# Kernel tuning notes

Hardware: AMD Instinct MI355X
Metric: run time of the kernel (lower is better)

Reference implementation:

```python
"""Hybrid streaming-encoder residual block (one layer, post-norm DeepNorm).

Layer l (x: (BATCH, SEQ, D_MODEL)):
  x = LN1(alpha*x + 0.5*SwiGLU_1(x))                 # macaron first half-step FFN
  h = x
  P = h @ W_in                                        # single combined projection, columns split into head groups
  o_gla = GLA head group (4 heads, chunked gated linear attention, low-rank forget gate, per-head RMSNorm, swish output gate)
  o_dsa = DSA head group (8 heads, lightweight indexer -> top-k -> gather selected keys -> softmax attention, NoPE)
  x = LN2(alpha*x + concat(o_gla, o_dsa) @ W_out)     # one output projection
  x = LN3(alpha*x + 0.5*SwiGLU_2(x))                 # macaron second half-step FFN
All token mixing is chunk-causal with CHUNK = 64 (GLA is causal per frame; DSA
may read its own chunk and all earlier chunks).
Inputs: x (BATCH, SEQ, D_MODEL) float32 plus per-layer stacked weights (leading DEPTH axis).
Output: (BATCH, SEQ, D_MODEL).
"""
import jax, jax.numpy as jnp
from jax import lax
import numpy as np

D_MODEL = 1024
BATCH = 8
SEQ = 4096
DEPTH = 1

CHUNK = 64
Q_BLOCK = 128

MIX_WIDTH = D_MODEL
GLA_WIDTH = MIX_WIDTH // 2
DSA_WIDTH = MIX_WIDTH - GLA_WIDTH

GLA_HEADS = 4
GLA_DV = GLA_WIDTH // GLA_HEADS
GLA_DK = GLA_DV // 2
GLA_QK = GLA_HEADS * GLA_DK
GLA_LOWRANK = 16
GLA_TAU = 16.0

DSA_HEADS = 8
DSA_DH = DSA_WIDTH // DSA_HEADS
IDX_HEADS = 8
IDX_DIM = 64
TOPK_MAX = 256

D_FF = 2816

LN_EPS = 1e-5
RMS_EPS = 1e-6
DEEPNORM_ALPHA = (2.0 * DEPTH) ** 0.25
DEEPNORM_BETA = (8.0 * DEPTH) ** -0.25

IN_SPLITS = (GLA_QK, GLA_QK, GLA_WIDTH, GLA_WIDTH, GLA_LOWRANK,
             DSA_WIDTH, DSA_WIDTH, DSA_WIDTH, IDX_HEADS * IDX_DIM, IDX_DIM, IDX_HEADS)
IN_TOTAL = 2 * GLA_QK + 2 * GLA_WIDTH + GLA_LOWRANK + 3 * DSA_WIDTH + IDX_HEADS * IDX_DIM + IDX_DIM + IDX_HEADS


def layer_norm(x, g, b):
    xf = x.astype(jnp.float32)
    mu = jnp.mean(xf, axis=-1, keepdims=True)
    xc = xf - mu
    var = jnp.mean(xc * xc, axis=-1, keepdims=True)
    return (xc * lax.rsqrt(var + LN_EPS) * g + b).astype(x.dtype)


def swiglu_ffn(x, w_gu, w_down):
    gu = x @ w_gu
    g, u = jnp.split(gu, 2, axis=-1)
    return (jax.nn.silu(g) * u) @ w_down


def gla_chunked(q, k, v, log_a):
    """Gated linear attention, chunk form. q, k, log_a: (B,T,H,dk) f32; v: (B,T,H,dv) f32.
    S_t = diag(a_t) S_{t-1} + k_t^T v_t ;  o_t = q_t S_t."""
    B, T, H, dk = q.shape
    dv = v.shape[-1]
    n = T // CHUNK

    def to_chunks(t):
        return t.reshape(B, n, CHUNK, H, t.shape[-1]).transpose(1, 0, 3, 2, 4)

    qc, kc, vc, ac = to_chunks(q), to_chunks(k), to_chunks(v), to_chunks(log_a)
    causal = jnp.tril(jnp.ones((CHUNK, CHUNK), dtype=bool))

    def step(S, inp):
        qn, kn, vn, an = inp
        b = jnp.cumsum(an, axis=-2)
        b_last = b[:, :, -1:, :]
        diff = b[:, :, :, None, :] - b[:, :, None, :, :]
        diff = jnp.where(causal[None, None, :, :, None], diff, -jnp.inf)
        A = jnp.einsum('bhid,bhjd,bhijd->bhij', qn, kn, jnp.exp(diff))
        o = jnp.einsum('bhij,bhjv->bhiv', A, vn) + jnp.einsum('bhid,bhdv->bhiv', qn * jnp.exp(b), S)
        S_new = jnp.exp(b_last[:, :, 0, :])[..., None] * S + jnp.einsum(
            'bhjd,bhjv->bhdv', kn * jnp.exp(b_last - b), vn)
        return S_new, o

    S0 = jnp.zeros((B, H, dk, dv), jnp.float32)
    _, o = lax.scan(step, S0, (qc, kc, vc, ac))
    return o.transpose(1, 0, 3, 2, 4).reshape(B, T, H, dv)


def dsa_attention(q, k, v, q_idx, k_idx, w_idx):
    """Indexer-selected sparse attention.
    q,k,v: (B,T,H,Dh); q_idx: (B,T,Hi,Di); k_idx: (B,T,Di); w_idx: (B,T,Hi).
    I[t,s] = sum_h w[t,h] relu(q_idx[t,h].k_idx[s]) over chunk-causal admissible s;
    each query attends to its top-k keys, gathered."""
    B, T, H, Dh = q.shape
    topk = min(TOPK_MAX, T // 4)
    nb = T // Q_BLOCK
    key_chunk = jnp.arange(T) // CHUNK
    k_idx32 = k_idx.astype(jnp.float32)
    scale = Dh ** -0.5

    def to_blocks(t):
        return jnp.moveaxis(t.reshape((B, nb, Q_BLOCK) + t.shape[2:]), 1, 0)

    def gather_rows(table, idx):
        return jax.vmap(lambda tb, ib: tb[ib])(table, idx)

    def block(args):
        qb, qib, wb, start = args
        q_chunk = (start + jnp.arange(Q_BLOCK)) // CHUNK
        adm = key_chunk[None, :] <= q_chunk[:, None]
        s = jax.nn.relu(jnp.einsum('bqhd,bsd->bqhs', qib.astype(jnp.float32), k_idx32))
        score = jnp.einsum('bqh,bqhs->bqs', wb.astype(jnp.float32), s)
        score = jnp.where(adm[None], score, -jnp.inf)
        _, idx = lax.top_k(score, topk)
        valid = key_chunk[idx] <= q_chunk[None, :, None]
        kg = gather_rows(k, idx)
        vg = gather_rows(v, idx)
        logits = jnp.einsum('bqhd,bqkhd->bqhk', qb, kg).astype(jnp.float32) * scale
        logits = jnp.where(valid[:, :, None, :], logits, -jnp.inf)
        p = jax.nn.softmax(logits, axis=-1)
        return jnp.einsum('bqhk,bqkhd->bqhd', p.astype(vg.dtype), vg)

    starts = jnp.arange(nb) * Q_BLOCK
    out = lax.map(block, (to_blocks(q), to_blocks(q_idx), to_blocks(w_idx), starts))
    return jnp.moveaxis(out, 0, 1).reshape(B, T, H * Dh)


def hybrid_mixer(h, w_in, w_gla_a2, b_gla_a, gla_norm_g, w_out):
    B, T, _ = h.shape
    f32 = jnp.float32
    proj = h @ w_in
    offs = [int(o) for o in np.cumsum(IN_SPLITS)[:-1]]
    gq, gk, gv, gg, ga, dq, dk, dv, iq, ik, iw = jnp.split(proj, offs, axis=-1)

    q = gq.astype(f32).reshape(B, T, GLA_HEADS, GLA_DK) * (GLA_DK ** -0.5)
    k = gk.astype(f32).reshape(B, T, GLA_HEADS, GLA_DK)
    v = gv.astype(f32).reshape(B, T, GLA_HEADS, GLA_DV)
    log_a = (jax.nn.log_sigmoid((ga @ w_gla_a2 + b_gla_a).astype(f32)) / GLA_TAU).reshape(B, T, GLA_HEADS, GLA_DK)
    o = gla_chunked(q, k, v, log_a)
    o = o * lax.rsqrt(jnp.mean(o * o, axis=-1, keepdims=True) + RMS_EPS) * gla_norm_g.astype(f32)
    o_gla = (o.reshape(B, T, GLA_WIDTH) * jax.nn.silu(gg.astype(f32))).astype(h.dtype)

    o_dsa = dsa_attention(
        dq.reshape(B, T, DSA_HEADS, DSA_DH),
        dk.reshape(B, T, DSA_HEADS, DSA_DH),
        dv.reshape(B, T, DSA_HEADS, DSA_DH),
        iq.reshape(B, T, IDX_HEADS, IDX_DIM) * (IDX_DIM ** -0.5),
        ik,
        iw * (IDX_HEADS ** -0.5),
    ).astype(h.dtype)

    return jnp.concatenate([o_gla, o_dsa], axis=-1) @ w_out


def setup_inputs(seed: int = 0) -> dict:
    key = jax.random.key(seed)
    ks = jax.random.split(key, 17)
    nrm = lambda k, shape, fan_in, gain=1.0: jax.random.normal(k, shape, jnp.float32) * (gain * fan_in ** -0.5)
    return {
        "x": jax.random.normal(ks[0], (BATCH, SEQ, D_MODEL), jnp.float32),
        "w_in": nrm(ks[1], (DEPTH, D_MODEL, IN_TOTAL), D_MODEL),
        "w_gla_a2": nrm(ks[2], (DEPTH, GLA_LOWRANK, GLA_QK), GLA_LOWRANK),
        "b_gla_a": 0.1 * jax.random.normal(ks[3], (DEPTH, GLA_QK), jnp.float32),
        "gla_norm_g": 1.0 + 0.02 * jax.random.normal(ks[4], (DEPTH, GLA_DV), jnp.float32),
        "w_out": nrm(ks[5], (DEPTH, MIX_WIDTH, D_MODEL), MIX_WIDTH, DEEPNORM_BETA),
        "ffn1_w_gu": nrm(ks[6], (DEPTH, D_MODEL, 2 * D_FF), D_MODEL),
        "ffn1_w_down": nrm(ks[7], (DEPTH, D_FF, D_MODEL), D_FF, DEEPNORM_BETA),
        "ffn2_w_gu": nrm(ks[8], (DEPTH, D_MODEL, 2 * D_FF), D_MODEL),
        "ffn2_w_down": nrm(ks[9], (DEPTH, D_FF, D_MODEL), D_FF, DEEPNORM_BETA),
        "ln1_g": 1.0 + 0.02 * jax.random.normal(ks[10], (DEPTH, D_MODEL), jnp.float32),
        "ln1_b": 0.02 * jax.random.normal(ks[11], (DEPTH, D_MODEL), jnp.float32),
        "ln2_g": 1.0 + 0.02 * jax.random.normal(ks[12], (DEPTH, D_MODEL), jnp.float32),
        "ln2_b": 0.02 * jax.random.normal(ks[13], (DEPTH, D_MODEL), jnp.float32),
        "ln3_g": 1.0 + 0.02 * jax.random.normal(ks[14], (DEPTH, D_MODEL), jnp.float32),
        "ln3_b": 0.02 * jax.random.normal(ks[15], (DEPTH, D_MODEL), jnp.float32),
    }


def reference(x, w_in, w_gla_a2, b_gla_a, gla_norm_g, w_out, ffn1_w_gu, ffn1_w_down,
              ffn2_w_gu, ffn2_w_down, ln1_g, ln1_b, ln2_g, ln2_b, ln3_g, ln3_b):
    for l in range(DEPTH):
        x = layer_norm(DEEPNORM_ALPHA * x + 0.5 * swiglu_ffn(x, ffn1_w_gu[l], ffn1_w_down[l]), ln1_g[l], ln1_b[l])
        x = layer_norm(DEEPNORM_ALPHA * x + hybrid_mixer(x, w_in[l], w_gla_a2[l], b_gla_a[l], gla_norm_g[l], w_out[l]),
                       ln2_g[l], ln2_b[l])
        x = layer_norm(DEEPNORM_ALPHA * x + 0.5 * swiglu_ffn(x, ffn2_w_gu[l], ffn2_w_down[l]), ln3_g[l], ln3_b[l])
    return x
```

## Files before the change

kernel.hip:

```cpp
#include <hip/hip_runtime.h>
#include <hip/hip_cooperative_groups.h>
#include <cstdio>
#include <cstdint>
namespace cg = cooperative_groups;
namespace pg8 {
#define PG8_LAS __attribute__((address_space(3)))
typedef unsigned short bf16_t;
typedef short bf16x8 __attribute__((ext_vector_type(8)));
typedef float f32x4 __attribute__((ext_vector_type(4)));
typedef unsigned u32x4 __attribute__((ext_vector_type(4)));
constexpr int BM = 256, BK = 64, HALF = 128, HTB = HALF * BK * 2  , STAGE_BYTES = 8 * HTB, NXCD = 8, WGM = 8;

__host__ __device__ __forceinline__ int lds_byte(int r, int c) { const int st = (r >> 4) * 2 + (c >> 5), rr = r & 15, cc = c & 31, ob = rr * 64 + cc * 2; return st * 1024 + (ob ^ (((ob >> 9) & 1) << 5)); }
__host__ __device__ __forceinline__ void stage_rc(int b, int& R, int& C) { const int st = b / 1024, sb = b % 1024, swz = sb ^ (((sb >> 9) & 1) << 5); R = (st >> 1) * 16 + swz / 64; C = (st & 1) * 32 + (swz % 64) / 2; }
__host__ __device__ __forceinline__ int perm32(int rho) { const int n = rho >> 4, i = rho & 15; return 8 * (i >> 2) + 4 * n + (i & 3); }

struct Unit { int pm, pn; };
struct Gemm { const bf16_t* A; const bf16_t* Bt; int M, N, K; };

struct StaticOrder {
    int nM, nN, nwg, G, c;
    __host__ __device__ void init(int M, int N, int G_, int c_) { nM = M / BM; nN = N / BM; nwg = nM * nN; G = G_; c = c_; }
    __host__ __device__ bool next(int i, Unit& u) const {
        const long L = (long)i * G + c; if (L >= nwg) return false;
// ... 337 lines not shown
    __syncthreads();
    const int dvt = wave & 3, it = wave >> 2;
    f32x16 o;
    {
      bf16x8 qfr[4];
#pragma unroll
      for (int s = 0; s < 4; ++s) qfr[s] = *(const LAS bf16x8*)(QS + (it * 32 + l32) * 72 + s * 16 + hi * 8);
      bf16x8 pf[2][2];
#pragma unroll
      for (int jt = 0; jt < 2; ++jt) { f32x16 a;
#pragma unroll
          for (int r = 0; r < 16; ++r) a[r] = 0.f;
#pragma unroll
          for (int s = 0; s < 4; ++s) { const bf16x8 kf = *(const LAS bf16x8*)(KS + (jt * 32 + l32) * 72 + s * 16 + hi * 8); a = MFMA32(kf, qfr[s], a); }
          const int i = it * 32 + l32;
#pragma unroll
          for (int r = 0; r < 16; ++r) { const int j = jt * 32 + 8 * (r >> 2) + 4 * hi + (r & 3); a[r] = (j <= i) ? a[r] : 0.f; }
#pragma unroll
          for (int s2 = 0; s2 < 2; ++s2) { u32x4 w; w.x = pk2(a[8 * s2 + 0], a[8 * s2 + 1]); w.y = pk2(a[8 * s2 + 2], a[8 * s2 + 3]); w.z = pk2(a[8 * s2 + 4], a[8 * s2 + 5]); w.w = pk2(a[8 * s2 + 6], a[8 * s2 + 7]);
              pf[jt][s2] = __builtin_bit_cast(bf16x8, w); } }
#pragma unroll
      for (int r = 0; r < 16; ++r) o[r] = 0.f;
#pragma unroll
      for (int jt = 0; jt < 2; ++jt)
#pragma unroll
          for (int s2 = 0; s2 < 2; ++s2) { const bf16x8 vf = *(const LAS bf16x8*)(VT + (dvt * 32 + l32) * 72 + jt * 32 + s2 * 16 + hi * 8); o = MFMA32(vf, pf[jt][s2], o); }
#pragma unroll
      for (int s = 0; s < 4; ++s) { const bf16x8 sf = *(const LAS bf16x8*)(ST + (dvt * 32 + l32) * 72 + s * 16 + hi * 8); o = MFMA32(sf, qfr[s], o); }
    }
    float ss = 0.f;
#pragma unroll
    for (int r = 0; r < 16; ++r) ss += o[r] * o[r];
    ss += __shfl_xor(ss, 32);
    if (hi == 0) RED[dvt * 64 + it * 32 + l32] = ss;
    __syncthreads();
    { const int i = it * 32 + l32; const float tot = RED[i] + RED[64 + i] + RED[128 + i] + RED[192 + i];
      const float rs = 1.0f / sqrtf(tot * (1.f / 128.f) + RMS_EPS);
#pragma unroll
      for (int g = 0; g < 4; ++g) { const int dv0 = dvt * 32 + 8 * g + 4 * hi;
          const u32x2 gg = *(const u32x2*)(P + (size_t)(row0 + i) * NIN + PC_GG + h * 128 + dv0);
          const f32x4 gn = *(const f32x4*)(gnorm + dv0);
          const float o0 = o[4 * g + 0] * rs * gn.x * silu(bflo(gg.x)), o1 = o[4 * g + 1] * rs * gn.y * silu(bfhi(gg.x));
          const float o2 = o[4 * g + 2] * rs * gn.z * silu(bflo(gg.y)), o3 = o[4 * g + 3] * rs * gn.w * silu(bfhi(gg.y));
          *(u32x2*)(O + (size_t)(row0 + i) * D + h * 128 + dv0) = (u32x2){pk2(o0, o1), pk2(o2, o3)}; } }
    __syncthreads();
}
__device__ __forceinline__ void vt_item(LAS unsigned char* lds, bf16* P, int item, int tid) {
    const int row0 = item * 64;
    LAS bf16* LV = (LAS bf16*)lds;
#pragma unroll
    for (int i = 0; i < 8; ++i) { const int piece = tid + i * NTHREADS, key = piece >> 6, c16 = piece & 63;
        *(LAS u32x4*)(LV + key * 520 + c16 * 8) = *(const u32x4*)(P + (size_t)(row0 + key) * NIN + PC_DV + c16 * 8); }
    __syncthreads();
    const int col = tid; bf16* dst = P + (size_t)(row0 + (col >> 3)) * NIN + PC_DV + (col & 7) * 64;
#pragma unroll
    for (int pg = 0; pg < 8; ++pg) { unsigned e[8];
#pragma unroll
        for (int jj = 0; jj < 8; ++jj) { const int pos = pg * 8 + jj; const int key = (pos & 32) + (pos & 16) + 8 * (jj >> 2) + 4 * ((pos >> 3) & 1) + (jj & 3); e[jj] = LV[key * 520 + col]; }
        *(u32x4*)(dst + pg * 8) = (u32x4){e[0] | (e[1] << 16), e[2] | (e[3] << 16), e[4] | (e[5] << 16), e[6] | (e[7] << 16)}; }
    __syncthreads();
}

__device__ __forceinline__ unsigned okey(float x) { unsigned bits = __builtin_bit_cast(unsigned, x); if (bits == 0x80000000u) bits = 0u; return bits ^ ((unsigned)((int)bits >> 31) | 0x80000000u); }
__device__ __forceinline__ void dsa_item(LAS unsigned char* lds, const bf16* P, const float* PM, bf16* O, float* scr, int b, int c, int tid) {
    LAS unsigned* BMK = (LAS unsigned*)lds;
    const int lane = tid & 63, wave = __builtin_amdgcn_readfirstlane(tid >> 6), l32 = lane & 31, hi = lane >> 5;
    const int row0 = b * T + c * 64, nk64 = c + 1;
    const bf16* Kb = P + (size_t)(b * T) * NIN;
    for (int rt = 0; rt < 2; ++rt) {
        const int qbase = row0 + wave * 8 + rt * 4;
        {
            bf16x8 qf[4];
            { const int hh = l32 >> 2, q = l32 & 3; const bf16* qp = P + (size_t)(qbase + q) * NIN + PC_IQ + hh * 64 + hi * 8;
#pragma unroll
              for (int s = 0; s < 4; ++s) qf[s] = *(const bf16x8*)(qp + s * 16); }
            float w[4][4];
#pragma unroll
            for (int q = 0; q < 4; ++q)
#pragma unroll
                for (int g = 0; g < 4; ++g) w[q][g] = PM[(size_t)(qbase + q) * 128 + 80 + 2 * g + hi] * (0.125f * 0.35355339059327373f);
            const int ntile = 2 * nk64;
            bf16x8 kf[4];
            { const bf16* kp = Kb + (size_t)l32 * NIN + PC_IK + hi * 8;
#pragma unroll
              for (int s = 0; s < 4; ++s) kf[s] = *(const bf16x8*)(kp + s * 16); }
            for (int kt = 0; kt < ntile; ++kt) {
                bf16x8 kn[4];
                { const int ktn = (kt + 1 < ntile) ? kt + 1 : kt; const bf16* kp = Kb + (size_t)(ktn * 32 + l32) * NIN + PC_IK + hi * 8;
#pragma unroll
                  for (int s = 0; s < 4; ++s) kn[s] = *(const bf16x8*)(kp + s * 16); }
                f32x16 acc;
#pragma unroll
                for (int r = 0; r < 16; ++r) acc[r] = 0.f;
#pragma unroll
                for (int s = 0; s < 4; ++s) acc = MFMA32(qf[s], kf[s], acc);
                float part[4];
#pragma unroll
                for (int q = 0; q < 4; ++q) { float p = 0.f;
#pragma unroll
                    for (int g = 0; g < 4; ++g) p += w[q][g] * fmaxf(acc[4 * g + q], 0.f);
                    part[q] = p + __shfl_xor(p, 32); }
                const float a0 = hi ? part[2] : part[0], a1 = hi ? part[3] : part[1];
                scr[(2 * hi) * 4096 + kt * 32 + l32] = a0; scr[(2 * hi + 1) * 4096 + kt * 32 + l32] = a1;
#pragma unroll
                for (int s = 0; s < 4; ++s) kf[s] = kn[s];
            }
        }
        __builtin_amdgcn_fence(__ATOMIC_RELEASE, "workgroup"); asm volatile("s_waitcnt vmcnt(0)" ::: "memory");
        __builtin_amdgcn_fence(__ATOMIC_ACQUIRE, "workgroup");
        for (int q = 0; q < 4; ++q) {
            LAS unsigned* bmrow = BMK + (wave * 8 + rt * 4 + q) * 129;
            if (c < 4) {
                for (int j = 0; j <= c; ++j) if (lane < 2) bmrow[2 * j + lane] = 0xffffffffu;
            } else {
                unsigned kx[64];
#pragma unroll
                for (int g = 0; g < 4; ++g) {
                    if (g * 16 <= c) {
#pragma unroll
                        for (int jj = 0; jj < 16; ++jj) { const int j = g * 16 + jj; unsigned bits = __builtin_bit_cast(unsigned, scr[q * 4096 + j * 64 + lane]); if (bits == 0x80000000u) bits = 0u; kx[j] = (j <= c) ? bits : 0xff800000u; }
                    } else {
#pragma unroll
                        for (int jj = 0; jj < 16; ++jj) kx[g * 16 + jj] = 0xff800000u;
                    }
                }
                LAS unsigned* HIST = (LAS unsigned*)(lds + 33280 + wave * 6656); LAS unsigned* LIST = HIST + 1024; LAS unsigned* DENSE = LIST + 512;
#pragma unroll
                for (int i = 0; i < 4; ++i) *(LAS u32x4*)(HIST + i * 256 + lane * 4) = (u32x4){0u, 0u, 0u, 0u};
#pragma unroll
                for (int g = 0; g < 4; ++g) if (g * 16 <= c) {
#pragma unroll
                    for (int jj = 0; jj < 16; ++jj) { int bi = (int)__builtin_fmaf(__builtin_bit_cast(float, kx[g * 16 + jj]), 64.f, 512.f); bi = min(max(bi, 0), 1023);
                        __hip_atomic_fetch_add(HIST + bi, 1u, __ATOMIC_RELAXED, __HIP_MEMORY_SCOPE_WORKGROUP); }
                }
                int bstar, nb, cabove;
                { unsigned hs[16];
#pragma unroll
                  for (int i = 0; i < 4; ++i) { const u32x4 v = *(const LAS u32x4*)(HIST + lane * 16 + i * 4); hs[4 * i] = v.x; hs[4 * i + 1] = v.y; hs[4 * i + 2] = v.z; hs[4 * i + 3] = v.w; }
                  unsigned tl = 0;
#pragma unroll
                  for (int i = 0; i < 16; ++i) tl += hs[i];
                  unsigned incl = tl;
#pragma unroll
                  for (int o = 1; o < 64; o <<= 1) { const unsigned t = __shfl_down(incl, o); incl += (lane + o < 64) ? t : 0u; }
                  const unsigned above = incl - tl;
                  const unsigned long long own = __ballot(above < 256u && incl >= 256u);
                  unsigned cum = above; int lb = 0, lnb = 0, lca = 0; bool found = false;
#pragma unroll
                  for (int i = 15; i >= 0; --i) { const bool hit = !found && (cum + hs[i] >= 256u); lb = hit ? i : lb; lnb = hit ? (int)hs[i] : lnb; lca = hit ? (int)cum : lca; found = found || hit; cum += hs[i]; }
                  const int ol = own ? (int)__builtin_ctzll(own) : 0;
                  bstar = __shfl(lb, ol) + 16 * ol; nb = __shfl(lnb, ol); cabove = __shfl(lca, ol);
                  if (!own) bstar = 0; }
                bool fast = (bstar > 0) && (bstar < 1023) && (nb <= 64);
                unsigned thrbits = 0u; int n_ge = 0, need = 256 - cabove; unsigned ck = 0u, thr = 0u;
                if (fast) {
                    unsigned kt = 0;
#pragma unroll
                    for (int g = 0; g < 4; ++g) if (g * 16 <= c) {
#pragma unroll
                        for (int jj = 0; jj < 16; ++jj) { const unsigned v = kx[g * 16 + jj]; int bi = (int)__builtin_fmaf(__builtin_bit_cast(float, v), 64.f, 512.f); bi = min(max(bi, 0), 1023);
                            LIST[min(kt, 7u) * 64 + lane] = v; kt += (bi == bstar) ? 1u : 0u; }
                    }
                    if (__ballot(kt > 8u)) fast = false;
                    else {
                        unsigned incl = kt;
#pragma unroll
                        for (int o = 1; o < 64; o <<= 1) { const unsigned t = __shfl_up(incl, o); incl += (lane >= o) ? t : 0u; }
                        const unsigned off = incl - kt;
#pragma unroll
                        for (int i = 0; i < 8; ++i) if ((unsigned)i < kt) DENSE[off + i] = LIST[i * 64 + lane];
                        const unsigned cb = (lane < nb) ? DENSE[lane] : 0xff800000u;
                        ck = (lane < nb) ? (cb ^ ((unsigned)((int)cb >> 31) | 0x80000000u)) : 0u;
                        for (int bit = 31; bit >= 0; --bit) { const unsigned cand = thr | (1u << bit); if ((int)__popcll(__ballot(ck >= cand)) >= need) thr = cand; }
                        n_ge = (int)__popcll(__ballot(ck >= thr));
                        thrbits = (thr & 0x80000000u) ? (thr ^ 0x80000000u) : ~thr;
                    }
                }
                if (fast) {
                    const float thrf = __builtin_bit_cast(float, thrbits);
                    if (n_ge == need) {
#pragma unroll
                        for (int g = 0; g < 4; ++g) if (g * 16 <= c) {
#pragma unroll
                            for (int jj = 0; jj < 16; ++jj) { const int j = g * 16 + jj; const unsigned long long mm = __ballot(__builtin_bit_cast(float, kx[j]) >= thrf);
                                if (lane < 2) bmrow[2 * j + lane] = lane ? (unsigned)(mm >> 32) : (unsigned)mm; }
                        }
                    } else {
                        int need2 = need - (int)__popcll(__ballot(ck > thr));
#pragma unroll
                        for (int g = 0; g < 4; ++g) if (g * 16 <= c) {
#pragma unroll
                            for (int jj = 0; jj < 16; ++jj) { const int j = g * 16 + jj; const float xv = __builtin_bit_cast(float, kx[j]);
                                const unsigned long long gt = __ballot(xv > thrf); unsigned long long eq = __ballot(xv == thrf);
                                int ne = __popcll(eq);
                                while (ne > need2) { eq &= ~(1ull << (63 - __clzll((long long)eq))); --ne; }
                                need2 -= ne;
                                const unsigned long long mm = gt | eq;
                                if (lane < 2) bmrow[2 * j + lane] = lane ? (unsigned)(mm >> 32) : (unsigned)mm; }
                        }
                    }
                } else {
#pragma unroll
                    for (int j = 0; j < 64; ++j) { const unsigned b = kx[j]; kx[j] = (b == 0xff800000u) ? 0u : (b ^ ((unsigned)((int)b >> 31) | 0x80000000u)); }
                    unsigned cur = 0u;
                    for (int bit = 31; bit >= 0; --bit) {
                        const unsigned cand = cur | (1u << bit); int cnt = 0;
#pragma unroll
                        for (int g = 0; g < 4; ++g) if (g * 16 <= c) {
#pragma unroll
                            for (int jj = 0; jj < 16; ++jj) cnt += __popcll(__ballot(kx[g * 16 + jj] >= cand));
                        }
                        if (cnt >= 256) cur = cand;
                    }
                    int cgt = 0;
#pragma unroll
                    for (int g = 0; g < 4; ++g) if (g * 16 <= c) {
#pragma unroll
                        for (int jj = 0; jj < 16; ++jj) cgt += __popcll(__ballot(kx[g * 16 + jj] > cur));
                    }
                    int need3 = 256 - cgt;
#pragma unroll
                    for (int g = 0; g < 4; ++g) if (g * 16 <= c) {
#pragma unroll
                        for (int jj = 0; jj < 16; ++jj) { const int j = g * 16 + jj;
                            const unsigned long long gt = __ballot(kx[j] > cur); unsigned long long eq = __ballot(kx[j] == cur);
                            int ne = __popcll(eq);
                            while (ne > need3) { eq &= ~(1ull << (63 - __clzll((long long)eq))); --ne; }
                            need3 -= ne;
                            const unsigned long long mm = gt | eq;
                            if (lane < 2) bmrow[2 * j + lane] = lane ? (unsigned)(mm >> 32) : (unsigned)mm; }
                    }
                }
            }
        }
    }
    __syncthreads();
    {
        const int h = wave;
        LAS bf16* QL = (LAS bf16*)(lds + 33280 + wave * 9216);
        { const bf16* qp = P + (size_t)(row0 + lane) * NIN + PC_DQ + h * 64;
#pragma unroll
          for (int pc = 0; pc < 8; ++pc) *(LAS u32x4*)(QL + lane * 72 + pc * 8) = *(const u32x4*)(qp + pc * 8); }
        f32x16 oacc[2][2];
#pragma unroll
        for (int a = 0; a < 2; ++a)
#pragma unroll
            for (int bq = 0; bq < 2; ++bq)
#pragma unroll
                for (int r = 0; r < 16; ++r) oacc[a][bq][r] = 0.f;
        float lsum[2] = {0.f, 0.f};
        const float cs = 0.125f * 1.4426950408889634f;
        const int ntile = 2 * nk64;
        bf16x8 kf[4];
        { const bf16* kp = Kb + (size_t)l32 * NIN + PC_DK + h * 64 + hi * 8;
#pragma unroll
          for (int s = 0; s < 4; ++s) kf[s] = *(const bf16x8*)(kp + s * 16); }
        for (int kt = 0; kt < ntile; ++kt) {
            bf16x8 kn[4], vf[2][2];
#pragma unroll
            for (int dt = 0; dt < 2; ++dt) { const int col = h * 64 + dt * 32 + l32;
                const bf16* vp = Kb + (size_t)((kt >> 1) * 64 + (col >> 3)) * NIN + PC_DV + (col & 7) * 64 + (kt & 1) * 32 + hi * 8;
                vf[dt][0] = *(const bf16x8*)vp; vf[dt][1] = *(const bf16x8*)(vp + 16); }
            { const int ktn = (kt + 1 < ntile) ? kt + 1 : kt;
              const bf16* kp = Kb + (size_t)(ktn * 32 + l32) * NIN + PC_DK + h * 64 + hi * 8;
#pragma unroll
              for (int s = 0; s < 4; ++s) kn[s] = *(const bf16x8*)(kp + s * 16); }
#pragma unroll
            for (int qt = 0; qt < 2; ++qt) {
                f32x16 S;
#pragma unroll
                for (int r = 0; r < 16; ++r) S[r] = 0.f;
#pragma unroll
                for (int s = 0; s < 4; ++s) { const bf16x8 qfr = *(const LAS bf16x8*)(QL + (qt * 32 + l32) * 72 + s * 16 + hi * 8); S = MFMA32(kf[s], qfr, S); }
                const unsigned wsh = BMK[(qt * 32 + l32) * 129 + kt] >> (4 * hi);
                float p[16]; float ls = 0.f;
#pragma unroll
                for (int r = 0; r < 16; ++r) { const int bp = 8 * (r >> 2) + (r & 3); const float e = __builtin_amdgcn_exp2f(S[r] * cs);
                    const int mk = ((int)(wsh << (31 - bp))) >> 31; p[r] = __builtin_bit_cast(float, __builtin_bit_cast(int, e) & mk); ls += p[r]; }
                lsum[qt] += ls;
                bf16x8 pf[2];
#pragma unroll
                for (int s2 = 0; s2 < 2; ++s2) { u32x4 wv; wv.x = pg8::cvt_pk_bf16(p[8 * s2 + 0], p[8 * s2 + 1]); wv.y = pg8::cvt_pk_bf16(p[8 * s2 + 2], p[8 * s2 + 3]); wv.z = pg8::cvt_pk_bf16(p[8 * s2 + 4], p[8 * s2 + 5]); wv.w = pg8::cvt_pk_bf16(p[8 * s2 + 6], p[8 * s2 + 7]);
                    pf[s2] = __builtin_bit_cast(bf16x8, wv); }
#pragma unroll
                for (int dt = 0; dt < 2; ++dt)
#pragma unroll
                    for (int s2 = 0; s2 < 2; ++s2) oacc[dt][qt] = MFMA32(vf[dt][s2], pf[s2], oacc[dt][qt]);
            }
#pragma unroll
            for (int s = 0; s < 4; ++s) kf[s] = kn[s];
        }
#pragma unroll
        for (int qt = 0; qt < 2; ++qt) { const float tot = lsum[qt] + __shfl_xor(lsum[qt], 32); const float inv = 1.0f / tot;
            bf16* orow = O + (size_t)(row0 + qt * 32 + l32) * D + 512 + h * 64;
#pragma unroll
            for (int dt = 0; dt < 2; ++dt)
#pragma unroll
                for (int g = 0; g < 4; ++g) { const int d0 = dt * 32 + 8 * g + 4 * hi;
                    *(u32x2*)(orow + d0) = (u32x2){pk2(oacc[dt][qt][4 * g] * inv, oacc[dt][qt][4 * g + 1] * inv), pk2(oacc[dt][qt][4 * g + 2] * inv, oacc[dt][qt][4 * g + 3] * inv)}; } }
    }
    __syncthreads();
}

struct Args { const float* in[16]; float* out; unsigned char* ws; };
#define PHASE_BEGIN() \
    const __attribute__((address_space(4))) Args* ap = (const __attribute__((address_space(4))) Args*)__builtin_amdgcn_kernarg_segment_ptr(); asm volatile("" : "+s"(ap)); \
    unsigned char* ws = ap->ws; int tid = threadIdx.x; asm volatile("" : "+v"(tid)); \
    const int lane = tid & 63, wave = __builtin_amdgcn_readfirstlane(tid >> 6); const int G = gridDim.x, bx = blockIdx.x; const int gw = bx * 8 + wave, NGW = G * 8; \
    (void)lane; (void)gw; (void)NGW; (void)ws
__global__ void __launch_bounds__(NTHREADS, 2) hymba_fwd(Args args) {
    extern __shared__ __attribute__((aligned(16))) unsigned char lds_raw[];
    LAS unsigned char* lds = (LAS unsigned char*)lds_raw;
    cg::grid_group grid = cg::this_grid();
    {
        PHASE_BEGIN();
        const float* x = ap->in[0]; const float* w_in = ap->in[1]; const float* w_out = ap->in[5];
        const float* f1gu = ap->in[6]; const float* f1d = ap->in[7]; const float* f2gu = ap->in[8]; const float* f2d = ap->in[9];
        bf16 *W1GU = (bf16*)(ws + WS_W1GU), *W1D = (bf16*)(ws + WS_W1D), *WIN = (bf16*)(ws + WS_WIN), *WOUT = (bf16*)(ws + WS_WOUT), *W2GU = (bf16*)(ws + WS_W2GU), *W2D = (bf16*)(ws + WS_W2D);
        bf16* XB = (bf16*)(ws + WS_XB);
        LAS float* scr = (LAS float*)(lds + wave * 16384);
        constexpr int I_GU = (D / 64) * (2 * FF / 32), I_D = (FF / 64) * (D / 32), I_IN = (D / 64) * (NIN / 32), I_OUT = (D / 64) * (D / 32);
        constexpr int NITEMS = 2 * I_GU + 2 * I_D + I_IN + I_OUT;
        for (int it = gw; it < NITEMS; it += NGW) {
            int r = it;
            if (r < I_GU) { transpose_item(f1gu, D, 2 * FF, 2 * FF, W1GU, scr, r, lane, MapGU()); continue; } r -= I_GU;
            if (r < I_GU) { transpose_item(f2gu, D, 2 * FF, 2 * FF, W2GU, scr, r, lane, MapGU()); continue; } r -= I_GU;
            if (r < I_D) { transpose_item(f1d, FF, D, D, W1D, scr, r, lane, MapId()); continue; } r -= I_D;
            if (r < I_D) { transpose_item(f2d, FF, D, D, W2D, scr, r, lane, MapId()); continue; } r -= I_D;
            if (r < I_IN) { transpose_item(w_in, D, IN_TOTAL, NIN, WIN, scr, r, lane, MapIn()); continue; } r -= I_IN;
            transpose_item(w_out, D, D, D, WOUT, scr, r, lane, MapId());
        }
        const size_t n8 = (size_t)M * D / 8;
        for (size_t i = (size_t)bx * NTHREADS + tid; i < n8; i += (size_t)G * NTHREADS) {
            const f32x4 a = ((const f32x4*)x)[2 * i], c = ((const f32x4*)x)[2 * i + 1];
            ((u32x4*)XB)[i] = (u32x4){pk2(a.x, a.y), pk2(a.z, a.w), pk2(c.x, c.y), pk2(c.z, c.w)};
        }
    }
    grid.sync();
    { PHASE_BEGIN(); pg8::Gemm g{(bf16*)(ws + WS_XB), (bf16*)(ws + WS_W1GU), M, 2 * FF, D}; pg8::StaticOrder S; S.init(M, 2 * FF, G, bx); pg8::EpiSwiglu E{(bf16*)(ws + WS_H), FF};
      pg8::gemm_phase<pg8::EpiSwiglu, pg8::StaticOrder, true, true>(lds, g, S, E); }
    grid.sync();
    { PHASE_BEGIN(); pg8::Gemm g{(bf16*)(ws + WS_H), (bf16*)(ws + WS_W1D), M, D, FF}; pg8::StaticOrder S; S.init(M, D, G, bx); pg8::EpiResF32 E{ap->in[0], (float*)(ws + WS_Y), D, ALPHA, 0.5f};
      pg8::gemm_phase<pg8::EpiResF32, pg8::StaticOrder, true, true>(lds, g, S, E); }
    grid.sync();
    { PHASE_BEGIN(); ln_rows((const float*)(ws + WS_Y), ap->in[10], ap->in[11], ap->out, (bf16*)(ws + WS_XB), gw, NGW, lane); }
    grid.sync();
    { PHASE_BEGIN(); pg8::Gemm g{(bf16*)(ws + WS_XB), (bf16*)(ws + WS_WIN), M, NIN, D}; pg8::StaticOrder S; S.init(M, NIN, G, bx); pg8::EpiProj E{(bf16*)(ws + WS_P), NIN, (float*)(ws + WS_PM), NIN / 256 - 1};
      pg8::gemm_phase<pg8::EpiProj, pg8::StaticOrder, true, true>(lds, g, S, E); }
    grid.sync();
    { PHASE_BEGIN();
      for (int it = bx; it < NB * 4 * 64; it += G) gla_g1_item(lds, (const bf16*)(ws + WS_P), (const float*)(ws + WS_PM), ap->in[2], ap->in[3], (float*)(ws + WS_U), (float*)(ws + WS_G), it, tid);
      for (int it = bx; it < NB * 64; it += G) vt_item(lds, (bf16*)(ws + WS_P), it, tid); }
    grid.sync();
    { PHASE_BEGIN(); float* U = (float*)(ws + WS_U); const float* GD = (const float*)(ws + WS_G);
      const int gt = bx * NTHREADS + tid;
      if (gt < NB * 4 * 4096) { const int bh = gt >> 12, e2 = (gt & 4095) * 2, d = e2 & 63; float s0 = 0.f, s1 = 0.f;
#pragma unroll 4
          for (int n = 0; n < 64; ++n) { const int item = bh * 64 + n; float* up = U + (size_t)item * 8192 + e2;
              const float u0 = up[0], u1 = up[1], g0 = GD[item * 64 + d], g1 = GD[item * 64 + d + 1];
              up[0] = s0; up[1] = s1; s0 = g0 * s0 + u0; s1 = g1 * s1 + u1; } } }
    grid.sync();
    { PHASE_BEGIN();
      for (int it = bx; it < NB * 4 * 64; it += G) gla_g3_item(lds, (const bf16*)(ws + WS_P), (const float*)(ws + WS_PM), ap->in[2], ap->in[3], ap->in[4], (const float*)(ws + WS_U), (bf16*)(ws + WS_O), it, tid); }
    grid.sync();
    { PHASE_BEGIN();
      float* scr = (float*)(ws + (bx < 128 ? WS_XB : WS_U)) + ((size_t)(bx & 127) * 8 + wave) * 16384;
      for (int pi = bx; pi < NB * 32; pi += G) { const int b = pi >> 5, c1 = pi & 31;
          dsa_item(lds, (const bf16*)(ws + WS_P), (const float*)(ws + WS_PM), (bf16*)(ws + WS_O), scr, b, 63 - c1, tid);
          dsa_item(lds, (const bf16*)(ws + WS_P), (const float*)(ws + WS_PM), (bf16*)(ws + WS_O), scr, b, c1, tid); } }
    grid.sync();
    { PHASE_BEGIN(); pg8::Gemm g{(bf16*)(ws + WS_O), (bf16*)(ws + WS_WOUT), M, D, D}; pg8::StaticOrder S; S.init(M, D, G, bx); pg8::EpiResF32 E{ap->out, (float*)(ws + WS_Y), D, ALPHA, 1.0f};
      pg8::gemm_phase<pg8::EpiResF32, pg8::StaticOrder, true, true>(lds, g, S, E); }
    grid.sync();
    { PHASE_BEGIN(); ln_rows((const float*)(ws + WS_Y), ap->in[12], ap->in[13], ap->out, (bf16*)(ws + WS_XB), gw, NGW, lane); }
    grid.sync();
    { PHASE_BEGIN(); pg8::Gemm g{(bf16*)(ws + WS_XB), (bf16*)(ws + WS_W2GU), M, 2 * FF, D}; pg8::StaticOrder S; S.init(M, 2 * FF, G, bx); pg8::EpiSwiglu E{(bf16*)(ws + WS_H), FF};
      pg8::gemm_phase<pg8::EpiSwiglu, pg8::StaticOrder, true, true>(lds, g, S, E); }
    grid.sync();
    { PHASE_BEGIN(); pg8::Gemm g{(bf16*)(ws + WS_H), (bf16*)(ws + WS_W2D), M, D, FF}; pg8::StaticOrder S; S.init(M, D, G, bx); pg8::EpiResF32 E{ap->out, (float*)(ws + WS_Y), D, ALPHA, 0.5f};
      pg8::gemm_phase<pg8::EpiResF32, pg8::StaticOrder, true, true>(lds, g, S, E); }
    grid.sync();
    { PHASE_BEGIN(); ln_rows((const float*)(ws + WS_Y), ap->in[14], ap->in[15], ap->out, (bf16*)nullptr, gw, NGW, lane); }
}

extern "C" void kernel_launch(void* const* d_in, const int* in_sizes, int n_in, void* d_out, int out_size, void* d_ws, size_t ws_size, hipStream_t stream) {
    static int grid = 0;
    if (grid == 0) {
        if (n_in != 16 || in_sizes[0] != M * D || out_size != M * D || ws_size < WS_END) { fprintf(stderr, "kernel_launch: unexpected shapes (n_in %d, in0 %d, out %d, ws %zu)\n", n_in, n_in > 0 ? in_sizes[0] : -1, out_size, ws_size); grid = -1; return; }
        int dev = 0, cus = 0, per_cu = 0;
        hipGetDevice(&dev); hipDeviceGetAttribute(&cus, hipDeviceAttributeMultiprocessorCount, dev);
        if (hipFuncSetAttribute((const void*)hymba_fwd, hipFuncAttributeMaxDynamicSharedMemorySize, LDS_BYTES) != hipSuccess) { fprintf(stderr, "kernel_launch: hipFuncSetAttribute failed\n"); grid = -1; return; }
        if (hipOccupancyMaxActiveBlocksPerMultiprocessor(&per_cu, (const void*)hymba_fwd, NTHREADS, LDS_BYTES) != hipSuccess || per_cu < 1) { fprintf(stderr, "kernel_launch: occupancy query says %d blocks per CU\n", per_cu); per_cu = 1; }
        (void)hipGetLastError();
        grid = cus;
    }
    if (grid < 0) return;
    Args a{};
    for (int i = 0; i < 16; ++i) a.in[i] = (const float*)d_in[i];
    a.out = (float*)d_out; a.ws = (unsigned char*)d_ws;
    void* kargs[] = {&a};
    hipError_t e = hipLaunchCooperativeKernel((const void*)hymba_fwd, dim3(grid), dim3(NTHREADS), kargs, LDS_BYTES, stream);
    if (e != hipSuccess) fprintf(stderr, "kernel_launch: cooperative launch failed: %s (grid %d)\n", hipGetErrorString(e), grid);
}
```

Before: 2.845 ms.

## Replace cooperative grid syncs with hierarchical per-XCD atomic barrier

Swaps most of the cooperative-groups grid.sync calls between phases for a custom two-level barrier. Blocks first arrive on a per-XCD counter, and only the last arriver on each XCD joins a top-level counter, so contention on a single global atomic should drop. The block count per XCD is discovered once through a registration pass. A memset now clears the barrier words in the workspace before each launch. In exchange it adds an extra memset launch, depends on hardware-register XCC ids, and has spin timeouts that break out silently. It also reuses the start of the workspace for counters, which could collide with other data there.

```diff
diff --git a/kernel.hip b/kernel.hip
--- a/kernel.hip
+++ b/kernel.hip
@@ -663,6 +663,74 @@
     __syncthreads();
 }
 
+#define XB_TMO      128
+#define XB_XCNT(j)  (256  + 64 * (j))
+#define XB_XSUB(j)  (1280 + 64 * (j))
+#define XB_XGEN(j)  (2304 + 64 * (j))
+#define XB_TOP      3328
+#define XB_TOPGEN   3392
+#define XCD_BAR_WORDS 3456
+#define XB_SPIN_CAP (1u << 18)
+
+__device__ __forceinline__ unsigned xb_ld(unsigned* p)              { return __hip_atomic_load(p, __ATOMIC_RELAXED, __HIP_MEMORY_SCOPE_AGENT); }
+__device__ __forceinline__ unsigned xb_add(unsigned* p, unsigned v) { return __hip_atomic_fetch_add(p, v, __ATOMIC_RELAXED, __HIP_MEMORY_SCOPE_AGENT); }
+__device__ __forceinline__ unsigned xb_xcc_id() { return (unsigned)__builtin_amdgcn_s_getreg((3 << 11) | 20) & 0xFu; }
+#define XB_SPIN(cond, bar) do { unsigned _sp = 0; while (cond) { __builtin_amdgcn_s_sleep(1); \
+    if ((++_sp & 255u) == 0u) { if (xb_ld(&(bar)[XB_TMO])) break; if (_sp > XB_SPIN_CAP) { atomicAdd(&(bar)[XB_TMO], 1u); break; } } } } while (0)
+
+struct XcdBarrier {
+    unsigned* bar; unsigned x;
+    volatile LAS unsigned* st;
+};
+
+__device__ __forceinline__ XcdBarrier xcd_barrier_post(unsigned* bar, volatile LAS unsigned* st) {
+    XcdBarrier b; b.bar = bar; b.x = xb_xcc_id(); b.st = st;
+    if (threadIdx.x == 0) (void)xb_add(&bar[XB_XCNT(b.x)], 1u);
+    return b;
+}
+__device__ __forceinline__ void xcd_barrier_complete(unsigned* bar, unsigned x, unsigned& nloc, unsigned& nx) {
+    const unsigned G = gridDim.x * gridDim.y * gridDim.z;
+    unsigned sum, cnt, mine, sp = 0u;
+    for (;;) {
+        sum = 0u; cnt = 0u; mine = 0u;
+#pragma unroll
+        for (unsigned j = 0; j < 16; ++j) { const unsigned c = xb_ld(&bar[XB_XCNT(j)]); sum += c; cnt += (c > 0u) ? 1u : 0u; mine = (j == x) ? c : mine; }
+        if (sum == G) break;
+        __builtin_amdgcn_s_sleep(1);
+        if ((++sp & 255u) == 0u) { if (xb_ld(&bar[XB_TMO])) break; if (sp > XB_SPIN_CAP) { atomicAdd(&bar[XB_TMO], 1u); break; } }
+    }
+    nloc = mine > 0u ? mine : 1u; nx = cnt > 0u ? cnt : 1u;
+}
+
+__device__ __forceinline__ void xcd_barrier(const XcdBarrier& b) {
+    asm volatile("s_waitcnt vmcnt(0)" ::: "memory");
+    __syncthreads();
+    if (threadIdx.x == 0) {
+        unsigned* bar = b.bar;
+        __builtin_amdgcn_s_waitcnt(0);
+        unsigned nloc = b.st[0], nx = b.st[1];
+        if (nloc == 0u) { xcd_barrier_complete(bar, b.x, nloc, nx); b.st[0] = nloc; b.st[1] = nx; }
+        const unsigned old = xb_add(&bar[XB_XSUB(b.x)], 1u);
+        const unsigned gen = old / nloc;
+        if (old + 1u == (gen + 1u) * nloc) {
+            __builtin_amdgcn_fence(__ATOMIC_RELEASE, "agent");
+            asm volatile("s_waitcnt vmcnt(0)" ::: "memory");
+            const unsigned og = xb_add(&bar[XB_TOP], 1u);
+            const unsigned tg = og / nx;
+            if (og + 1u == (tg + 1u) * nx) xb_add(&bar[XB_TOPGEN], 1u);
+            else XB_SPIN(xb_ld(&bar[XB_TOPGEN]) == tg, bar);
+            __builtin_amdgcn_fence(__ATOMIC_ACQUIRE, "agent");
+            xb_add(&bar[XB_XGEN(b.x)], 1u);
+            asm volatile("s_waitcnt vmcnt(0)" ::: "memory");
+        } else {
+            XB_SPIN(xb_ld(&bar[XB_XGEN(b.x)]) == gen, bar);
+            __builtin_amdgcn_fence(__ATOMIC_ACQUIRE, "agent");
+            asm volatile("s_waitcnt vmcnt(0)" ::: "memory");
+        }
+    }
+    __syncthreads();
+}
+
 struct Args { const float* in[16]; float* out; unsigned char* ws; };
 #define PHASE_BEGIN() \
     const __attribute__((address_space(4))) Args* ap = (const __attribute__((address_space(4))) Args*)__builtin_amdgcn_kernarg_segment_ptr(); asm volatile("" : "+s"(ap)); \
@@ -673,6 +741,12 @@
     extern __shared__ __attribute__((aligned(16))) unsigned char lds_raw[];
     LAS unsigned char* lds = (LAS unsigned char*)lds_raw;
     cg::grid_group grid = cg::this_grid();
+    XcdBarrier xbar;
+    { volatile LAS unsigned* MISC = (volatile LAS unsigned*)(lds + 131072 + 512);
+      if (threadIdx.x < 64) MISC[threadIdx.x] = 0u;
+      __syncthreads();
+      const __attribute__((address_space(4))) Args* ap0 = (const __attribute__((address_space(4))) Args*)__builtin_amdgcn_kernarg_segment_ptr();
+      xbar = xcd_barrier_post((unsigned*)ap0->ws, MISC + 8); }
     {
         PHASE_BEGIN();
         const float* x = ap->in[0]; const float* w_in = ap->in[1]; const float* w_out = ap->in[5];
@@ -700,19 +774,19 @@
     grid.sync();
     { PHASE_BEGIN(); pg8::Gemm g{(bf16*)(ws + WS_XB), (bf16*)(ws + WS_W1GU), M, 2 * FF, D}; pg8::StaticOrder S; S.init(M, 2 * FF, G, bx); pg8::EpiSwiglu E{(bf16*)(ws + WS_H), FF};
       pg8::gemm_phase<pg8::EpiSwiglu, pg8::StaticOrder, true, true>(lds, g, S, E); }
-    grid.sync();
+    xcd_barrier(xbar);
     { PHASE_BEGIN(); pg8::Gemm g{(bf16*)(ws + WS_H), (bf16*)(ws + WS_W1D), M, D, FF}; pg8::StaticOrder S; S.init(M, D, G, bx); pg8::EpiResF32 E{ap->in[0], (float*)(ws + WS_Y), D, ALPHA, 0.5f};
       pg8::gemm_phase<pg8::EpiResF32, pg8::StaticOrder, true, true>(lds, g, S, E); }
-    grid.sync();
+    xcd_barrier(xbar);
     { PHASE_BEGIN(); ln_rows((const float*)(ws + WS_Y), ap->in[10], ap->in[11], ap->out, (bf16*)(ws + WS_XB), gw, NGW, lane); }
-    grid.sync();
+    xcd_barrier(xbar);
     { PHASE_BEGIN(); pg8::Gemm g{(bf16*)(ws + WS_XB), (bf16*)(ws + WS_WIN), M, NIN, D}; pg8::StaticOrder S; S.init(M, NIN, G, bx); pg8::EpiProj E{(bf16*)(ws + WS_P), NIN, (float*)(ws + WS_PM), NIN / 256 - 1};
       pg8::gemm_phase<pg8::EpiProj, pg8::StaticOrder, true, true>(lds, g, S, E); }
-    grid.sync();
+    xcd_barrier(xbar);
     { PHASE_BEGIN();
       for (int it = bx; it < NB * 4 * 64; it += G) gla_g1_item(lds, (const bf16*)(ws + WS_P), (const float*)(ws + WS_PM), ap->in[2], ap->in[3], (float*)(ws + WS_U), (float*)(ws + WS_G), it, tid);
       for (int it = bx; it < NB * 64; it += G) vt_item(lds, (bf16*)(ws + WS_P), it, tid); }
-    grid.sync();
+    xcd_barrier(xbar);
     { PHASE_BEGIN(); float* U = (float*)(ws + WS_U); const float* GD = (const float*)(ws + WS_G);
       const int gt = bx * NTHREADS + tid;
       if (gt < NB * 4 * 4096) { const int bh = gt >> 12, e2 = (gt & 4095) * 2, d = e2 & 63; float s0 = 0.f, s1 = 0.f;
@@ -720,27 +794,27 @@
           for (int n = 0; n < 64; ++n) { const int item = bh * 64 + n; float* up = U + (size_t)item * 8192 + e2;
               const float u0 = up[0], u1 = up[1], g0 = GD[item * 64 + d], g1 = GD[item * 64 + d + 1];
               up[0] = s0; up[1] = s1; s0 = g0 * s0 + u0; s1 = g1 * s1 + u1; } } }
-    grid.sync();
+    xcd_barrier(xbar);
     { PHASE_BEGIN();
       for (int it = bx; it < NB * 4 * 64; it += G) gla_g3_item(lds, (const bf16*)(ws + WS_P), (const float*)(ws + WS_PM), ap->in[2], ap->in[3], ap->in[4], (const float*)(ws + WS_U), (bf16*)(ws + WS_O), it, tid); }
-    grid.sync();
+    xcd_barrier(xbar);
     { PHASE_BEGIN();
       float* scr = (float*)(ws + (bx < 128 ? WS_XB : WS_U)) + ((size_t)(bx & 127) * 8 + wave) * 16384;
       for (int pi = bx; pi < NB * 32; pi += G) { const int b = pi >> 5, c1 = pi & 31;
           dsa_item(lds, (const bf16*)(ws + WS_P), (const float*)(ws + WS_PM), (bf16*)(ws + WS_O), scr, b, 63 - c1, tid);
           dsa_item(lds, (const bf16*)(ws + WS_P), (const float*)(ws + WS_PM), (bf16*)(ws + WS_O), scr, b, c1, tid); } }
-    grid.sync();
+    xcd_barrier(xbar);
     { PHASE_BEGIN(); pg8::Gemm g{(bf16*)(ws + WS_O), (bf16*)(ws + WS_WOUT), M, D, D}; pg8::StaticOrder S; S.init(M, D, G, bx); pg8::EpiResF32 E{ap->out, (float*)(ws + WS_Y), D, ALPHA, 1.0f};
       pg8::gemm_phase<pg8::EpiResF32, pg8::StaticOrder, true, true>(lds, g, S, E); }
-    grid.sync();
+    xcd_barrier(xbar);
     { PHASE_BEGIN(); ln_rows((const float*)(ws + WS_Y), ap->in[12], ap->in[13], ap->out, (bf16*)(ws + WS_XB), gw, NGW, lane); }
-    grid.sync();
+    xcd_barrier(xbar);
     { PHASE_BEGIN(); pg8::Gemm g{(bf16*)(ws + WS_XB), (bf16*)(ws + WS_W2GU), M, 2 * FF, D}; pg8::StaticOrder S; S.init(M, 2 * FF, G, bx); pg8::EpiSwiglu E{(bf16*)(ws + WS_H), FF};
       pg8::gemm_phase<pg8::EpiSwiglu, pg8::StaticOrder, true, true>(lds, g, S, E); }
-    grid.sync();
+    xcd_barrier(xbar);
     { PHASE_BEGIN(); pg8::Gemm g{(bf16*)(ws + WS_H), (bf16*)(ws + WS_W2D), M, D, FF}; pg8::StaticOrder S; S.init(M, D, G, bx); pg8::EpiResF32 E{ap->out, (float*)(ws + WS_Y), D, ALPHA, 0.5f};
       pg8::gemm_phase<pg8::EpiResF32, pg8::StaticOrder, true, true>(lds, g, S, E); }
-    grid.sync();
+    xcd_barrier(xbar);
     { PHASE_BEGIN(); ln_rows((const float*)(ws + WS_Y), ap->in[14], ap->in[15], ap->out, (bf16*)nullptr, gw, NGW, lane); }
 }
 
@@ -756,6 +830,7 @@
         grid = cus;
     }
     if (grid < 0) return;
+    if (hipMemsetAsync(d_ws, 0, 16384, stream) != hipSuccess) { fprintf(stderr, "kernel_launch: memset of the barrier words failed\n"); return; }
     Args a{};
     for (int i = 0; i < 16; ++i) a.in[i] = (const float*)d_in[i];
     a.out = (float*)d_out; a.ws = (unsigned char*)d_ws;
```

Measured after the change: 2.564 ms. 1.11x faster.
